# Optimization experiments

Measured on AMD Instinct MI355X. Metric: run time of the kernel, lower is better.

## Reference

```python
import math
import jax
import jax.numpy as jnp
from jax import lax

D_MODEL = 1024
BATCH = 4
SEQ = 4096
DEPTH = 4

GRID_W = 64
CTX_LEN = 256
N_MOD = 9
MACARON = 0.5
ALPHA = (2 * DEPTH) ** 0.25
BETA = (8 * DEPTH) ** -0.25
LN_EPS = 1e-5
RMS_EPS = 1e-6
F_TINY = 1e-20
FFN_HIDDEN = 2816

HG_DK = 128
HG_DV = 128
HG_HEADS = (D_MODEL // 2) // HG_DV
HG_K = HG_HEADS * HG_DK
HG_V = HG_HEADS * HG_DV
HG_CHUNK = 64
POOL_WINDOWS = (2, 4, 8, 16)
POOL_GROUPS = 4
POOL_WIDTH = D_MODEL // 2
POOL_GC = POOL_WIDTH // POOL_GROUPS
EVEN_SIZES = (HG_K, HG_V, HG_V, HG_K, HG_K, POOL_WIDTH)
EVEN_IN = sum(EVEN_SIZES)
EVEN_SPLITS = tuple(sum(EVEN_SIZES[:i + 1]) for i in range(len(EVEN_SIZES) - 1))
EVEN_MIX = HG_V + POOL_WIDTH

DA_HD = 64
DA_VD = 2 * DA_HD
DA_HEADS = D_MODEL // DA_VD
DA_QK = DA_HEADS * 2 * DA_HD
ODD_IN = 2 * DA_QK + DA_HEADS * DA_VD
ODD_MIX = DA_HEADS * DA_VD
Q_BLOCK = 128
ROPE_BASE = 10000.0
ROPE_AXIS = DA_HD // 2

N_EVEN = (DEPTH + 1) // 2
N_ODD = DEPTH // 2


def layer_norm(x, g, b):
    xf = x.astype(jnp.float32)
    mu = jnp.mean(xf, axis=-1, keepdims=True)
    xc = xf - mu
    var = jnp.mean(xc * xc, axis=-1, keepdims=True)
    y = xc * lax.rsqrt(var + LN_EPS) * g.astype(jnp.float32) + b.astype(jnp.float32)
    return y.astype(x.dtype)


def rms_norm(x, w):
    xf = x.astype(jnp.float32)
    y = xf * lax.rsqrt(jnp.mean(xf * xf, axis=-1, keepdims=True) + RMS_EPS)
    return (y * w.astype(jnp.float32)).astype(x.dtype)


def modulate(x, shift, scale):
    return x * (1.0 + scale) + shift


def swiglu(h, w_in, w_out):
    a, b = jnp.split(h @ w_in, 2, axis=-1)
    return (jax.nn.silu(a) * b) @ w_out


def ffn_substep(x, mods, w_in, w_out, g, b):
    shift, scale, gate = mods
    y = swiglu(modulate(x, shift, scale), w_in, w_out)
    return layer_norm(ALPHA * x + MACARON * gate * y, g, b)


def to_heads(a, hd):
    bsz, n, _ = a.shape
    return a.reshape(bsz, n, -1, hd).transpose(0, 2, 1, 3)


def from_heads(a):
    bsz, nh, n, hd = a.shape
    return a.transpose(0, 2, 1, 3).reshape(bsz, n, nh * hd)


def gla_chunk_scan(q, k, v, log_f, s0):
    bsz, nh, t, _ = q.shape
    dv = v.shape[-1]
    n = t // HG_CHUNK

    def to_chunks(a):
        return jnp.moveaxis(a.reshape(bsz, nh, n, HG_CHUNK, a.shape[-1]), 2, 0)

    causal = jnp.tril(jnp.ones((HG_CHUNK, HG_CHUNK), dtype=bool))

    def step(s, inp):
        qi, ki, vi, gi = inp
        b = jnp.cumsum(gi.astype(jnp.float32), axis=-2)
        diff = b[..., :, None, :] - b[..., None, :, :]
        decay = jnp.where(causal[:, :, None], jnp.exp(jnp.minimum(diff, 0.0)), 0.0)
        scores = jnp.einsum('bhtd,bhsd,bhtsd->bhts', qi, ki, decay)
        o = (jnp.einsum('bhts,bhsv->bhtv', scores, vi)
             + jnp.einsum('bhtd,bhdv->bhtv', qi * jnp.exp(b), s))
        b_last = b[..., -1:, :]
        s_new = (jnp.exp(b_last[..., 0, :])[..., None] * s
                 + jnp.einsum('bhsd,bhsv->bhdv', ki * jnp.exp(b_last - b), vi))
        return s_new, o

    s_fin, o = lax.scan(step, s0, (to_chunks(q), to_chunks(k), to_chunks(v), to_chunks(log_f)))
    o = jnp.moveaxis(o, 0, 2).reshape(bsz, nh, t, dv)
    return o, s_fin


def hgrn2_gates(f_raw, lb):
    z = to_heads(f_raw, HG_DK).astype(jnp.float32)
    lbh = lb.reshape(HG_HEADS, 1, HG_DK)
    f = lbh + (1.0 - lbh) * jax.nn.sigmoid(z)
    log_f = jnp.log(jnp.maximum(f, F_TINY))
    return log_f, 1.0 - f


def hgrn2_bidir(q_c, i_c, f_c, q_l, i_l, f_l, lb):
    flip = lambda a: jnp.flip(a, axis=2)
    bsz = q_c.shape[0]
    zero = jnp.zeros((bsz, HG_HEADS, HG_DK, HG_DV), jnp.float32)
    lf, k = hgrn2_gates(f_c[0], lb[0])
    o_cf, s_cf = gla_chunk_scan(q_c, k, i_c, lf, zero)
    lf, k = hgrn2_gates(f_l[0], lb[0])
    o_lf, _ = gla_chunk_scan(q_l, k, i_l, lf, s_cf)
    lf, k = hgrn2_gates(f_c[1], lb[1])
    o_cb, s_cb = gla_chunk_scan(flip(q_c), flip(k), flip(i_c), flip(lf), zero)
    lf, k = hgrn2_gates(f_l[1], lb[1])
    o_lb, _ = gla_chunk_scan(flip(q_l), flip(k), flip(i_l), flip(lf), s_cb)
    return o_cf + flip(o_cb), o_lf + flip(o_lb)


def multiscale_pool(u, pool_w, pool_scale):
    bsz, n, _ = u.shape
    uf = u.astype(jnp.float32)
    csum = jnp.concatenate([jnp.zeros((bsz, 1, POOL_WIDTH), jnp.float32), jnp.cumsum(uf, axis=1)], axis=1)
    pos = jnp.arange(n)
    groups = []
    for gi, w in enumerate(POOL_WINDOWS):
        lo = jnp.clip(pos - w // 2, 0, n)
        hi = jnp.clip(pos + (w - w // 2), 0, n)
        sl = slice(gi * POOL_GC, (gi + 1) * POOL_GC)
        win_sum = csum[:, hi, sl] - csum[:, lo, sl]
        count = (hi - lo).astype(jnp.float32)[None, :, None]
        groups.append(win_sum / count - uf[:, :, sl])
    pooled = jnp.stack(groups, axis=2)
    y = jnp.einsum('bngc,gcd->bngd', pooled, pool_w.astype(jnp.float32)).reshape(bsz, n, POOL_WIDTH)
    return (y * pool_scale.astype(jnp.float32)).astype(u.dtype)


def hgrn2_pool_mixer(h_lat, h_ctx, w_in, w_out, lb, norm_w, pool_w, pool_scale, need_ctx):
    def split(h):
        q, i, g, f_fw, f_bw, u = jnp.split(h @ w_in, EVEN_SPLITS, axis=-1)
        return to_heads(q, HG_DK) * HG_DK ** -0.5, to_heads(i, HG_DV), g, (f_fw, f_bw), u

    q_l, i_l, g_l, f_l, u_l = split(h_lat)
    q_c, i_c, g_c, f_c, u_c = split(h_ctx)
    o_c, o_l = hgrn2_bidir(q_c, i_c, f_c, q_l, i_l, f_l, lb)

    def readout(o, g, u):
        rec = from_heads(rms_norm(o, norm_w)).astype(u.dtype) * jax.nn.silu(g)
        return jnp.concatenate([rec, multiscale_pool(u, pool_w, pool_scale)], axis=-1) @ w_out

    y_lat = readout(o_l, g_l, u_l)
    y_ctx = readout(o_c, g_c, u_c) if need_ctx else None
    return y_lat, y_ctx


def axial_rope_tables(t):
    rows = t // GRID_W
    row = jnp.repeat(jnp.arange(rows, dtype=jnp.float32), GRID_W)
    col = jnp.tile(jnp.arange(GRID_W, dtype=jnp.float32), rows)
    inv_freq = ROPE_BASE ** (-jnp.arange(0, ROPE_AXIS, 2, dtype=jnp.float32) / ROPE_AXIS)
    ang_r = row[:, None] * inv_freq
    ang_c = col[:, None] * inv_freq
    ang = jnp.concatenate([ang_r, ang_r, ang_c, ang_c], axis=-1)
    return jnp.cos(ang), jnp.sin(ang)


def rotate_half(a):
    a1, a2 = jnp.split(a, 2, axis=-1)
    return jnp.concatenate([-a2, a1], axis=-1)


def apply_axial_rope(a, cos, sin):
    a_r, a_c = jnp.split(a, 2, axis=-1)
    return a * cos + jnp.concatenate([rotate_half(a_r), rotate_half(a_c)], axis=-1) * sin


def lambda_init(layer):
    return 0.8 - 0.6 * math.exp(-0.3 * layer)


def diff_attention_mixer(h_lat, h_ctx, w_in, w_out, lam_vec, sub_w, lam_init, need_ctx):
    bsz, t, _ = h_lat.shape

    def project(h):
        n = h.shape[1]
        q, k, v = jnp.split(h @ w_in, (DA_QK, 2 * DA_QK), axis=-1)
        q = q.reshape(bsz, n, DA_HEADS, 2, DA_HD).transpose(0, 2, 3, 1, 4) * DA_HD ** -0.5
        k = k.reshape(bsz, n, DA_HEADS, 2, DA_HD).transpose(0, 2, 3, 1, 4)
        return q, k, to_heads(v, DA_VD)

    q_l, k_l, v_l = project(h_lat)
    q_c, k_c, v_c = project(h_ctx)
    cos, sin = axial_rope_tables(t)
    q_l = apply_axial_rope(q_l, cos, sin).astype(h_lat.dtype)
    k_l = apply_axial_rope(k_l, cos, sin).astype(h_lat.dtype)
    lv = lam_vec.astype(jnp.float32)
    lam = jnp.exp(jnp.sum(lv[0] * lv[1])) - jnp.exp(jnp.sum(lv[2] * lv[3])) + lam_init

    def diff_attend(q, k, v):
        s = jnp.einsum('bhmqd,bhmkd->bhmqk', q, k).astype(jnp.float32)
        p = jax.nn.softmax(s, axis=-1)
        w = p[:, :, 0] - lam * p[:, :, 1]
        return jnp.einsum('bhqk,bhkv->bhqv', w.astype(v.dtype), v)

    k_all = jnp.concatenate([k_c, k_l], axis=3)
    v_all = jnp.concatenate([v_c, v_l], axis=2)
    n_blk = t // Q_BLOCK
    q_blocks = jnp.moveaxis(q_l.reshape(bsz, DA_HEADS, 2, n_blk, Q_BLOCK, DA_HD), 3, 0)
    o_l = lax.map(lambda qb: diff_attend(qb, k_all, v_all), q_blocks)
    o_l = jnp.moveaxis(o_l, 0, 2).reshape(bsz, DA_HEADS, t, DA_VD)

    def readout(o):
        return from_heads(rms_norm(o, sub_w) * (1.0 - lam_init)) @ w_out

    y_lat = readout(o_l)
    y_ctx = readout(diff_attend(q_c, k_c, v_c)) if need_ctx else None
    return y_lat, y_ctx


def setup_inputs(seed: int = 0) -> dict:
    key = jax.random.key(seed)
    ks = jax.random.split(key, 20)
    D = D_MODEL

    def nrm(k, shape, s):
        return jax.random.normal(k, shape, jnp.float32) * s

    return {
        'x': nrm(ks[0], (BATCH, SEQ, D), 1.0),
        'c': nrm(ks[1], (BATCH, D), 1.0),
        'ctx': nrm(ks[2], (BATCH, CTX_LEN, D), 1.0),
        'c_ctx': nrm(ks[3], (D,), 1.0),
        'w_ada': nrm(ks[4], (DEPTH, D, N_MOD * D), 0.5 * D ** -0.5),
        'b_ada': nrm(ks[5], (DEPTH, N_MOD * D), 0.02),
        'ln_g': 1.0 + nrm(ks[6], (DEPTH, 3, D), 0.02),
        'ln_b': nrm(ks[7], (DEPTH, 3, D), 0.02),
        'w_ffn_in': nrm(ks[8], (DEPTH, 2, D, 2 * FFN_HIDDEN), D ** -0.5),
        'w_ffn_out': nrm(ks[9], (DEPTH, 2, FFN_HIDDEN, D), BETA * FFN_HIDDEN ** -0.5),
        'w_in_even': nrm(ks[10], (N_EVEN, D, EVEN_IN), D ** -0.5),
        'w_out_even': nrm(ks[11], (N_EVEN, EVEN_MIX, D), BETA * EVEN_MIX ** -0.5),
        'hg_lb': nrm(ks[12], (N_EVEN, 2, HG_K), 0.5),
        'hg_norm_w': 1.0 + nrm(ks[13], (N_EVEN, HG_DV), 0.02),
        'pool_w': nrm(ks[14], (N_EVEN, POOL_GROUPS, POOL_GC, POOL_GC), POOL_GC ** -0.5),
        'pool_scale': 1.0 + nrm(ks[15], (N_EVEN, POOL_WIDTH), 0.1),
        'w_in_odd': nrm(ks[16], (N_ODD, D, ODD_IN), D ** -0.5),
        'w_out_odd': nrm(ks[17], (N_ODD, ODD_MIX, D), BETA * ODD_MIX ** -0.5),
        'da_lambda': nrm(ks[18], (N_ODD, 4, DA_HD), 0.1),
        'da_sub_w': 1.0 + nrm(ks[19], (N_ODD, DA_VD), 0.02),
    }


def reference(x, c, ctx, c_ctx, w_ada, b_ada, ln_g, ln_b, w_ffn_in, w_ffn_out,
              w_in_even, w_out_even, hg_lb, hg_norm_w, pool_w, pool_scale,
              w_in_odd, w_out_odd, da_lambda, da_sub_w):
    lb_soft = jax.nn.softmax(hg_lb.astype(jnp.float32), axis=0)
    lb_all = jnp.cumsum(lb_soft, axis=0) - lb_soft[0]
    c_act = jax.nn.silu(c)
# ... rest of the reference not shown
```

## Files before the change

kernel.hip:

```cpp
#include <hip/hip_runtime.h>
#include <hip/hip_cooperative_groups.h>
#include <cstdio>
namespace cg = cooperative_groups;

typedef __attribute__((ext_vector_type(8))) short bf16x8;
typedef __attribute__((ext_vector_type(4))) float f32x4;
typedef unsigned short u16;

#ifndef MULTI_LAUNCH
#define MULTI_LAUNCH 0
#endif

constexpr int D = 1024, NB = 4, SEQ = 4096, CTX = 256, FH = 2816;
constexpr int ML = NB * SEQ, MC = NB * CTX, MT = ML + MC;
constexpr int TK = CTX + SEQ;
constexpr int NCH = TK / 64;
constexpr float ALPHA = 1.6817928305074290f;
constexpr float LOG2E = 1.4426950408889634f;

constexpr size_t al256(size_t x) { return (x + 255) & ~(size_t)255; }
constexpr size_t OFF_WFI = 0;
constexpr size_t OFF_WFO = OFF_WFI + al256((size_t)4 * 2 * 5632 * 1024 * 2);
constexpr size_t OFF_WMI = OFF_WFO + al256((size_t)4 * 2 * 1024 * 2816 * 2);
constexpr size_t OFF_WMO = OFF_WMI + al256((size_t)4 * 3072 * 1024 * 2);
constexpr size_t OFF_WPL = OFF_WMO + al256((size_t)4 * 1024 * 1024 * 2);
constexpr size_t OFF_MODS = OFF_WPL + al256((size_t)2 * 4 * 128 * 128 * 2);
constexpr size_t OFF_LB = OFF_MODS + al256((size_t)4 * 5 * 9216 * 4);
constexpr size_t OFF_LAM = OFF_LB + al256((size_t)2 * 2 * 512 * 4);
constexpr size_t OFF_ROPE = OFF_LAM + 256;
constexpr size_t OFF_DEC = OFF_ROPE + al256((size_t)64 * 16 * 2 * 4);
constexpr size_t OFF_X = OFF_DEC + al256((size_t)32 * NCH * 128 * 4);
constexpr size_t OFF_H = OFF_X + al256((size_t)MT * 1024 * 4);
constexpr size_t OFF_PROJ = OFF_H + al256((size_t)MT * 1024 * 2);
constexpr size_t OFF_VT = OFF_PROJ + al256((size_t)MT * 3072 * 2);
constexpr size_t OFF_MIX = OFF_VT + al256((size_t)NB * 8 * 128 * TK * 2);
constexpr size_t OFF_POOLED = OFF_MIX + al256((size_t)MT * 1024 * 2);
constexpr size_t OFF_HID = OFF_POOLED + al256((size_t)MT * 512 * 2);
constexpr size_t OFF_Y = OFF_HID + al256((size_t)MT * FH * 2);
constexpr size_t OFF_END = OFF_Y + al256((size_t)MT * 1024 * 4);
constexpr size_t OFF_BAR = OFF_END;
constexpr size_t OFF_END2 = OFF_BAR + al256((size_t)3456 * 4);
constexpr size_t OFF_U = OFF_HID;
static_assert((size_t)32 * NCH * 16384 * 4 <= OFF_END - OFF_HID, "U alias too big");

struct P {
  const float *x, *c, *ctx, *c_ctx, *w_ada, *b_ada, *ln_g, *ln_b, *w_ffn_in, *w_ffn_out, *w_in_even, *w_out_even,
      *hg_lb, *hg_norm_w, *pool_w, *pool_scale, *w_in_odd, *w_out_odd, *da_lambda, *da_sub_w;
  float* out;
  char* ws;
};

__device__ __forceinline__ u16 f2bf(float f) {
  unsigned u = __float_as_uint(f);
  u += 0x7fffu + ((u >> 16) & 1u);
  return (u16)(u >> 16);
}
__device__ __forceinline__ float bf2f(u16 h) { return __uint_as_float(((unsigned)h) << 16); }
__device__ __forceinline__ unsigned pk2(float a, float b) { return (unsigned)f2bf(a) | ((unsigned)f2bf(b) << 16); }
__device__ __forceinline__ float sigm(float z) { return 1.f / (1.f + __expf(-z)); }
__device__ __forceinline__ float silu(float z) { return z / (1.f + __expf(-z)); }
__device__ __forceinline__ float ex2(float x) { return __builtin_amdgcn_exp2f(x); }
__device__ __forceinline__ void glds16(const void* g, void* l) {
  __builtin_amdgcn_global_load_lds((const unsigned*)g, (unsigned*)l, 16, 0, 0);
}
__device__ __forceinline__ int get_tid() { int t = threadIdx.x; asm volatile("" : "+v"(t)); return t; }
__device__ __forceinline__ int swz128(int row, int ch) { return row * 128 + ((ch ^ ((row >> 1) & 7)) << 4); }
__device__ __forceinline__ int swz256(int row, int ch) { return row * 256 + ((ch ^ (row & 15)) << 4); }
__device__ __forceinline__ f32x4 mfma16(bf16x8 a, bf16x8 b, f32x4 c) {
  return __builtin_amdgcn_mfma_f32_16x16x32_bf16(a, b, c, 0, 0, 0);
}
__device__ __forceinline__ float xor_sum(float v, int m) { return v + __shfl_xor(v, m, 64); }
__device__ __forceinline__ float xor_max(float v, int m) { return fmaxf(v, __shfl_xor(v, m, 64)); }
__device__ __forceinline__ void row_bpos(int row, int& b, int& pos) {
  if (row < ML) { b = row >> 12; pos = CTX + (row & 4095); }
  else { int r = row - ML; b = r >> 8; pos = r & 255; }
}
__device__ __forceinline__ int mod_row(int row) { return row < ML ? (row >> 12) : 4; }

constexpr int BM = 128, BN = 128, BK = 64;

template <class Epi>
__device__ __forceinline__ void gemm_tile(const u16* __restrict__ A, int lda, const u16* __restrict__ Bt, int ldb, int K,
                                          int m0, int n0, char* smem, const Epi& epi) {
  const int tid = get_tid(), lane = tid & 63, wid = tid >> 6, wr = wid >> 1, wc = wid & 1, fr = lane & 15, fq = lane >> 4;
  f32x4 acc[4][4];
#pragma unroll
  for (int m = 0; m < 4; ++m)
#pragma unroll
    for (int n = 0; n < 4; ++n) acc[m][n] = f32x4{0.f, 0.f, 0.f, 0.f};
  const int nk = K / BK;
  const u16* ga[4];
  const u16* gb[4];
#pragma unroll
  for (int i = 0; i < 4; ++i) {
    int q = tid + i * 256, row = q >> 3, ch = (q & 7) ^ ((row >> 1) & 7);
    ga[i] = A + (size_t)(m0 + row) * lda + ch * 8;
    gb[i] = Bt + (size_t)(n0 + row) * ldb + ch * 8;
  }
  __syncthreads();
#pragma unroll
  for (int i = 0; i < 4; ++i) {
    glds16(ga[i], smem + (tid + i * 256) * 16);
    glds16(gb[i], smem + 16384 + (tid + i * 256) * 16);
  }
  for (int kt = 0; kt < nk; ++kt) {
    __syncthreads();
    char* cur = smem + (kt & 1) * 32768;
    if (kt + 1 < nk) {
      char* nxt = smem + ((kt + 1) & 1) * 32768;
#pragma unroll
      for (int i = 0; i < 4; ++i) {
        glds16(ga[i] + (kt + 1) * BK, nxt + (tid + i * 256) * 16);
        glds16(gb[i] + (kt + 1) * BK, nxt + 16384 + (tid + i * 256) * 16);
      }
    }
#pragma unroll
    for (int ks = 0; ks < 2; ++ks) {
      bf16x8 a[4], b[4];
#pragma unroll
      for (int m = 0; m < 4; ++m) a[m] = *(const bf16x8*)(cur + swz128(wr * 64 + m * 16 + fr, ks * 4 + fq));
#pragma unroll
      for (int n = 0; n < 4; ++n) b[n] = *(const bf16x8*)(cur + 16384 + swz128(wc * 64 + n * 16 + fr, ks * 4 + fq));
#pragma unroll
      for (int m = 0; m < 4; ++m)
#pragma unroll
        for (int n = 0; n < 4; ++n) acc[m][n] = mfma16(b[n], a[m], acc[m][n]);
    }
  }
  epi(acc, m0 + wr * 64, n0 + wc * 64, fr, fq);
}

template <class Epi>
__device__ __forceinline__ void gemm_phase(const u16* A, int lda, const u16* Bt, int M, int N, int K, char* smem,
                                           const Epi& epi) {
  const int nM = M / BM, nN = N / BN, ntile = nM * nN;
  constexpr int WGM = 16;
  for (int t = blockIdx.x; t < ntile; t += gridDim.x) {
    int nig = WGM * nN, gid = t / nig, fm = gid * WGM, gsz = min(nM - fm, WGM);
    int pm = fm + (t % nig) % gsz, pn = (t % nig) / gsz;
    gemm_tile(A, lda, Bt, K, K, pm * BM, pn * BN, smem, epi);
  }
}

struct EpiSwiglu {
  u16* hid;
  __device__ __forceinline__ void operator()(f32x4 (&acc)[4][4], int rb, int cb, int fr, int fq) const {
#pragma unroll
    for (int m = 0; m < 4; ++m)
#pragma unroll
      for (int n = 0; n < 4; n += 2) {
        int row = rb + m * 16 + fr, hc = (cb >> 1) + (n >> 1) * 16 + fq * 4;
        uint2 v = {pk2(silu(acc[m][n][0]) * acc[m][n + 1][0], silu(acc[m][n][1]) * acc[m][n + 1][1]),
                   pk2(silu(acc[m][n][2]) * acc[m][n + 1][2], silu(acc[m][n][3]) * acc[m][n + 1][3])};
        *(uint2*)(hid + (size_t)row * FH + hc) = v;
      }
  }
};
struct EpiF32 {
  u16* y;
  __device__ __forceinline__ void operator()(f32x4 (&acc)[4][4], int rb, int cb, int fr, int fq) const {
#pragma unroll
    for (int m = 0; m < 4; ++m)
#pragma unroll
      for (int n = 0; n < 4; ++n)
        *(uint2*)(y + (size_t)(rb + m * 16 + fr) * D + cb + n * 16 + fq * 4) =
            uint2{pk2(acc[m][n][0], acc[m][n][1]), pk2(acc[m][n][2], acc[m][n][3])};
  }
};
struct EpiPool {
  u16* mix; const float* scale; int g;
  __device__ __forceinline__ void operator()(f32x4 (&acc)[4][4], int rb, int cb, int fr, int fq) const {
#pragma unroll
    for (int n = 0; n < 4; ++n) {
      int col = g * 128 + cb + n * 16 + fq * 4;
      float4 sc = *(const float4*)(scale + col);
#pragma unroll
      for (int m = 0; m < 4; ++m) {
        uint2 v = {pk2(acc[m][n][0] * sc.x, acc[m][n][1] * sc.y), pk2(acc[m][n][2] * sc.z, acc[m][n][3] * sc.w)};
        *(uint2*)(mix + (size_t)(rb + m * 16 + fr) * D + 512 + col) = v;
      }
    }
  }
};
__device__ __forceinline__ void store_vt(u16* vt, int nh, f32x4 (&acc)[4][4], int rb, int fcol0, int fr, int fq) {
#pragma unroll
  for (int m = 0; m < 4; ++m) {
    int row = rb + m * 16 + fr, b, pos;
    row_bpos(row, b, pos);
#pragma unroll
    for (int n = 0; n < 4; ++n) {
      int fc = fcol0 + n * 16 + fq * 4, h = fc >> 7, f = fc & 127;
      u16* o = vt + ((size_t)((b * nh + h) * 128 + f)) * TK + pos;
#pragma unroll
      for (int j = 0; j < 4; ++j) o[(size_t)j * TK] = f2bf(acc[m][n][j]);
    }
  }
}
struct EpiProjEven {
  u16* proj; u16* vt;
  __device__ __forceinline__ void operator()(f32x4 (&acc)[4][4], int rb, int cb, int fr, int fq) const {
    if (cb >= 512 && cb < 1024) { store_vt(vt, 4, acc, rb, cb - 512, fr, fq); return; }
    const float sc = (cb < 512) ? 0.08838834764831845f : 1.f;
#pragma unroll
    for (int m = 0; m < 4; ++m)
#pragma unroll
      for (int n = 0; n < 4; ++n) {
        uint2 v = {pk2(acc[m][n][0] * sc, acc[m][n][1] * sc), pk2(acc[m][n][2] * sc, acc[m][n][3] * sc)};
        *(uint2*)(proj + (size_t)(rb + m * 16 + fr) * 3072 + cb + n * 16 + fq * 4) = v;
      }
  }
};
struct EpiProjOdd {
  u16* proj; u16* vt; const float* rope;
  __device__ __forceinline__ void operator()(f32x4 (&acc)[4][4], int rb, int cb, int fr, int fq) const {
    if (cb >= 2048) { store_vt(vt, 8, acc, rb, cb - 2048, fr, fq); return; }
    const float sc = (cb < 1024) ? 0.125f * LOG2E : 1.f;
#pragma unroll
    for (int m = 0; m < 4; ++m) {
      int row = rb + m * 16 + fr;
      f32x4 v0 = acc[m][0], v1 = acc[m][1], v2 = acc[m][2], v3 = acc[m][3];
      if (row < ML) {
        int t = row & 4095, pr = t >> 6, pc = t & 63;
        const float* rr = rope + (pr * 16 + fq * 4) * 2;
        const float* rc = rope + (pc * 16 + fq * 4) * 2;
        float4 r0 = *(const float4*)rr, r1 = *(const float4*)(rr + 4), c0 = *(const float4*)rc, c1 = *(const float4*)(rc + 4);
        float cs[4] = {r0.x, r0.z, r1.x, r1.z}, sn[4] = {r0.y, r0.w, r1.y, r1.w};
        float cs2[4] = {c0.x, c0.z, c1.x, c1.z}, sn2[4] = {c0.y, c0.w, c1.y, c1.w};
#pragma unroll
        for (int j = 0; j < 4; ++j) {
          float a0 = v0[j] * cs[j] - v1[j] * sn[j], a1 = v1[j] * cs[j] + v0[j] * sn[j];
          float a2 = v2[j] * cs2[j] - v3[j] * sn2[j], a3 = v3[j] * cs2[j] + v2[j] * sn2[j];
          v0[j] = a0; v1[j] = a1; v2[j] = a2; v3[j] = a3;
        }
      }
      u16* o = proj + (size_t)row * 3072 + cb + fq * 4;
      *(uint2*)(o) = uint2{pk2(v0[0] * sc, v0[1] * sc), pk2(v0[2] * sc, v0[3] * sc)};
      *(uint2*)(o + 16) = uint2{pk2(v1[0] * sc, v1[1] * sc), pk2(v1[2] * sc, v1[3] * sc)};
      *(uint2*)(o + 32) = uint2{pk2(v2[0] * sc, v2[1] * sc), pk2(v2[2] * sc, v2[3] * sc)};
      *(uint2*)(o + 48) = uint2{pk2(v3[0] * sc, v3[1] * sc), pk2(v3[2] * sc, v3[3] * sc)};
    }
  }
};

__device__ __forceinline__ void convert_tile(const float* __restrict__ src, int K, int N, u16* __restrict__ dst, int tile,
                                             bool swiglu, char* smem) {
  float* t = (float*)smem;
  const int tid = get_tid();
  const int nN = N / 64, nt = tile % nN, kt = tile / nN, k0 = kt * 64, n0 = nt * 64;
  __syncthreads();
#pragma unroll
  for (int i = 0; i < 4; ++i) {
    int k = (tid >> 4) + 16 * i, n4 = (tid & 15) * 4;
    float4 v = *(const float4*)(src + (size_t)(k0 + k) * N + n0 + n4);
    t[k * 65 + n4] = v.x; t[k * 65 + n4 + 1] = v.y; t[k * 65 + n4 + 2] = v.z; t[k * 65 + n4 + 3] = v.w;
  }
  __syncthreads();
#pragma unroll
  for (int i = 0; i < 2; ++i) {
    int q = tid + i * 256, n = q >> 3, kc = (q & 7) * 8;
    int c = n0 + n, nr = c;
    if (swiglu) nr = (c < FH) ? (32 * (c >> 4) + (c & 15)) : (32 * ((c - FH) >> 4) + 16 + ((c - FH) & 15));
    uint4 o = {pk2(t[kc * 65 + n], t[(kc + 1) * 65 + n]), pk2(t[(kc + 2) * 65 + n], t[(kc + 3) * 65 + n]),
               pk2(t[(kc + 4) * 65 + n], t[(kc + 5) * 65 + n]), pk2(t[(kc + 6) * 65 + n], t[(kc + 7) * 65 + n])};
    *(uint4*)(dst + (size_t)nr * K + k0 + kc) = o;
  }
}

__device__ void phase_prep(const P& p, char* smem) {
  const int tid = get_tid();
  constexpr int N_ADA = 576, N_TR = 4 * 5248 + 32;
  for (int item = blockIdx.x; item < N_ADA + N_TR + 1; item += gridDim.x) {
    if (item < N_ADA) {
      float* act = (float*)smem;
      float* red = (float*)(smem + 20480);
      const int l = item / 144, cb = (item % 144) * 64;
      __syncthreads();
      for (int i = tid; i < 5120; i += 256) {
        int r = i >> 10, k = i & 1023;
        float v = r < 4 ? p.c[r * 1024 + k] : p.c_ctx[k];
        act[i] = silu(v);
      }
      __syncthreads();
      const int tx = tid & 63, kg = tid >> 6;
      float a0 = 0, a1 = 0, a2 = 0, a3 = 0, a4 = 0;
      const float* w = p.w_ada + ((size_t)l * 1024 + kg * 256) * 9216 + cb + tx;
#pragma unroll 8
      for (int k = 0; k < 256; ++k) {
        float wv = w[(size_t)k * 9216];
        int kk = kg * 256 + k;
        a0 += act[kk] * wv; a1 += act[1024 + kk] * wv; a2 += act[2048 + kk] * wv; a3 += act[3072 + kk] * wv;
        a4 += act[4096 + kk] * wv;
      }
      red[(kg * 5 + 0) * 64 + tx] = a0; red[(kg * 5 + 1) * 64 + tx] = a1; red[(kg * 5 + 2) * 64 + tx] = a2;
      red[(kg * 5 + 3) * 64 + tx] = a3; red[(kg * 5 + 4) * 64 + tx] = a4;
      __syncthreads();
      for (int i = tid; i < 320; i += 256) {
        int r = i >> 6, x = i & 63;
        float s = red[(0 * 5 + r) * 64 + x] + red[(1 * 5 + r) * 64 + x] + red[(2 * 5 + r) * 64 + x] + red[(3 * 5 + r) * 64 + x];
        ((float*)(p.ws + OFF_MODS))[(size_t)(l * 5 + r) * 9216 + cb + x] = s + p.b_ada[l * 9216 + cb + x];
      }
    } else if (item < N_ADA + N_TR) {
      int idx = item - N_ADA;
      if (idx < 4 * 5248) {
        int l = idx / 5248, r = idx % 5248;
        if (r < 2816) {
          int f = r / 1408, tile = r % 1408;
          convert_tile(p.w_ffn_in + (size_t)(l * 2 + f) * 1024 * 5632, 1024, 5632,
                       (u16*)(p.ws + OFF_WFI) + (size_t)(l * 2 + f) * 5632 * 1024, tile, true, smem);
        } else if (r < 4224) {
          int f = (r - 2816) / 704, tile = (r - 2816) % 704;
          convert_tile(p.w_ffn_out + (size_t)(l * 2 + f) * 2816 * 1024, 2816, 1024,
                       (u16*)(p.ws + OFF_WFO) + (size_t)(l * 2 + f) * 1024 * 2816, tile, false, smem);
        } else if (r < 4992) {
          const float* src = (l & 1) ? p.w_in_odd + (size_t)(l >> 1) * 1024 * 3072 : p.w_in_even + (size_t)(l >> 1) * 1024 * 3072;
          convert_tile(src, 1024, 3072, (u16*)(p.ws + OFF_WMI) + (size_t)l * 3072 * 1024, r - 4224, false, smem);
        } else {
          const float* src = (l & 1) ? p.w_out_odd + (size_t)(l >> 1) * 1024 * 1024 : p.w_out_even + (size_t)(l >> 1) * 1024 * 1024;
          convert_tile(src, 1024, 1024, (u16*)(p.ws + OFF_WMO) + (size_t)l * 1024 * 1024, r - 4992, false, smem);
        }
      } else {
        int i2 = idx - 4 * 5248, eg = i2 >> 2, tile = i2 & 3;
        convert_tile(p.pool_w + (size_t)eg * 128 * 128, 128, 128, (u16*)(p.ws + OFF_WPL) + (size_t)eg * 128 * 128, tile, false, smem);
      }
    } else {
      float* LB = (float*)(p.ws + OFF_LB);
      for (int i = tid; i < 1024; i += 256) {
        float a0 = p.hg_lb[i], a1 = p.hg_lb[1024 + i];
        float mx = fmaxf(a0, a1), e0 = __expf(a0 - mx), e1 = __expf(a1 - mx);
        LB[i] = 0.f;
        LB[1024 + i] = e1 / (e0 + e1);
      }
      if (tid < 2) {
        const float* lv = p.da_lambda + tid * 256;
        float s0 = 0, s1 = 0;
        for (int i = 0; i < 64; ++i) { s0 += lv[i] * lv[64 + i]; s1 += lv[128 + i] * lv[192 + i]; }
        float li = 0.8f - 0.6f * expf(-0.3f * (float)(2 * tid + 1));
        ((float*)(p.ws + OFF_LAM))[tid] = expf(s0) - expf(s1) + li;
      }
      float* rope = (float*)(p.ws + OFF_ROPE);
      for (int i = tid; i < 1024; i += 256) {
        int pos = i >> 4, fi = i & 15;
        float inv = exp2f(-(float)fi * (13.287712379549449f / 16.f));
        float ang = (float)pos * inv;
        float k = rintf(ang * 0.15915494309189535f);
        float r = fmaf(-k, 6.28125f, ang);
        r = fmaf(-k, 1.9353071795864769e-3f, r);
        rope[i * 2] = cosf(r);
        rope[i * 2 + 1] = sinf(r);
      }
    }
  }
}

__device__ void phase_rows(const P& p, int mode, int l, int sub, int M, bool final_out) {
  const int tid = get_tid(), lane = tid & 63, wid = tid >> 6;
  float* X = (float*)(p.ws + OFF_X);
  const u16* Y = (const u16*)(p.ws + OFF_Y);
  u16* H = (u16*)(p.ws + OFF_H);
  const float* MODS = (const float*)(p.ws + OFF_MODS);
  int nl, si;
  if (mode == 0) { nl = 0; si = 0; }
  else if (sub == 0) { nl = l; si = 3; }
  else if (sub == 1) { nl = l; si = 6; }
  else { nl = l + 1; si = 0; }
  const float gs = (sub == 1) ? 1.f : 0.5f;
  const float* lg = p.ln_g + (size_t)(l * 3 + sub) * D;
  const float* lbp = p.ln_b + (size_t)(l * 3 + sub) * D;
  for (int row0 = (blockIdx.x * 4 + wid) * 2; row0 < M; row0 += gridDim.x * 8) {
    const int mr = mod_row(row0);
    float v[2][16];
    if (mode == 0) {
#pragma unroll
      for (int r = 0; r < 2; ++r) {
        const int row = row0 + r;
        const float* src = row < ML ? p.x + (size_t)row * D : p.ctx + (size_t)(row - ML) * D;
#pragma unroll
        for (int i = 0; i < 4; ++i) {
          float4 t = *(const float4*)(src + i * 256 + lane * 4);
          v[r][i * 4] = t.x; v[r][i * 4 + 1] = t.y; v[r][i * 4 + 2] = t.z; v[r][i * 4 + 3] = t.w;
        }
      }
    } else {
      const float* gate = MODS + (size_t)(l * 5 + mr) * 9216 + (2 + 3 * sub) * 1024;
      float4 xv[2][4]; uint2 yv[2][4]; float4 gv[4];
#pragma unroll
      for (int r = 0; r < 2; ++r)
#pragma unroll
        for (int i = 0; i < 4; ++i) {
          int c = i * 256 + lane * 4;
          xv[r][i] = *(const float4*)(X + (size_t)(row0 + r) * D + c);
          yv[r][i] = *(const uint2*)(Y + (size_t)(row0 + r) * D + c);
        }
#pragma unroll
      for (int i = 0; i < 4; ++i) gv[i] = *(const float4*)(gate + i * 256 + lane * 4);
      float s[2] = {0.f, 0.f};
#pragma unroll
      for (int r = 0; r < 2; ++r)
#pragma unroll
        for (int i = 0; i < 4; ++i) {
          float y0 = bf2f((u16)(yv[r][i].x & 0xffff)), y1 = bf2f((u16)(yv[r][i].x >> 16));
          float y2 = bf2f((u16)(yv[r][i].y & 0xffff)), y3 = bf2f((u16)(yv[r][i].y >> 16));
          v[r][i * 4] = ALPHA * xv[r][i].x + gs * gv[i].x * y0; v[r][i * 4 + 1] = ALPHA * xv[r][i].y + gs * gv[i].y * y1;
          v[r][i * 4 + 2] = ALPHA * xv[r][i].z + gs * gv[i].z * y2; v[r][i * 4 + 3] = ALPHA * xv[r][i].w + gs * gv[i].w * y3;
          s[r] += v[r][i * 4] + v[r][i * 4 + 1] + v[r][i * 4 + 2] + v[r][i * 4 + 3];
        }
#pragma unroll
      for (int o = 1; o < 64; o <<= 1) { s[0] = xor_sum(s[0], o); s[1] = xor_sum(s[1], o); }
      float q[2] = {0.f, 0.f};
#pragma unroll
      for (int r = 0; r < 2; ++r) {
        const float mu = s[r] * (1.f / 1024.f);
#pragma unroll
        for (int i = 0; i < 16; ++i) { v[r][i] -= mu; q[r] += v[r][i] * v[r][i]; }
      }
#pragma unroll
      for (int o = 1; o < 64; o <<= 1) { q[0] = xor_sum(q[0], o); q[1] = xor_sum(q[1], o); }
#pragma unroll
      for (int i = 0; i < 4; ++i) {
        int c = i * 256 + lane * 4;
        float4 g4 = *(const float4*)(lg + c), b4 = *(const float4*)(lbp + c);
#pragma unroll
        for (int r = 0; r < 2; ++r) {
          const float rstd = rsqrtf(q[r] * (1.f / 1024.f) + 1e-5f);
          v[r][i * 4] = v[r][i * 4] * rstd * g4.x + b4.x; v[r][i * 4 + 1] = v[r][i * 4 + 1] * rstd * g4.y + b4.y;
          v[r][i * 4 + 2] = v[r][i * 4 + 2] * rstd * g4.z + b4.z; v[r][i * 4 + 3] = v[r][i * 4 + 3] * rstd * g4.w + b4.w;
        }
      }
    }
    if (final_out) {
#pragma unroll
      for (int r = 0; r < 2; ++r)
#pragma unroll
        for (int i = 0; i < 4; ++i)
          *(float4*)(p.out + (size_t)(row0 + r) * D + i * 256 + lane * 4) =
              float4{v[r][i * 4], v[r][i * 4 + 1], v[r][i * 4 + 2], v[r][i * 4 + 3]};
      continue;
    }
    const float* sh = MODS + (size_t)(nl * 5 + mr) * 9216 + si * 1024;
#pragma unroll
    for (int i = 0; i < 4; ++i) {
      int c = i * 256 + lane * 4;
      float4 s4 = *(const float4*)(sh + c), c4 = *(const float4*)(sh + 1024 + c);
#pragma unroll
      for (int r = 0; r < 2; ++r) {
        *(float4*)(X + (size_t)(row0 + r) * D + c) = float4{v[r][i * 4], v[r][i * 4 + 1], v[r][i * 4 + 2], v[r][i * 4 + 3]};
        uint2 hv = {pk2(v[r][i * 4] * (1.f + c4.x) + s4.x, v[r][i * 4 + 1] * (1.f + c4.y) + s4.y),
                    pk2(v[r][i * 4 + 2] * (1.f + c4.z) + s4.z, v[r][i * 4 + 3] * (1.f + c4.w) + s4.w)};
        *(uint2*)(H + (size_t)(row0 + r) * D + c) = hv;
      }
    }
  }
}

__device__ void phase_attn(const P& p, int l, char* smem) {
  const int tid = get_tid(), lane = tid & 63, w = tid >> 6, fr = lane & 15, fq = lane >> 4;
  const u16* PROJ = (const u16*)(p.ws + OFF_PROJ);
  const u16* VT = (const u16*)(p.ws + OFF_VT);
  u16* MIX = (u16*)(p.ws + OFF_MIX);
  const float lam = ((const float*)(p.ws + OFF_LAM))[l >> 1];
  const float lam_init = 0.8f - 0.6f * expf(-0.3f * (float)l);
  const float* subw = p.da_sub_w + (l >> 1) * 128;
  const int n_items = (l == 3) ? 2048 : 2176;
  for (int item = blockIdx.x; item < n_items; item += gridDim.x) {
    int b, h, qrow0, nkt;
    if (item < 2048) { b = item >> 9; h = (item >> 6) & 7; qrow0 = b * 4096 + (item & 63) * 64; nkt = 68; }
    else { int it = item - 2048; b = it >> 5; h = (it >> 2) & 7; qrow0 = ML + b * 256 + (it & 3) * 64; nkt = 4; }
    bf16x8 qf[2][2];
    {
      const u16* qp = PROJ + (size_t)(qrow0 + w * 16 + fr) * 3072 + h * 128 + fq * 8;
#pragma unroll
      for (int m = 0; m < 2; ++m)
#pragma unroll
        for (int ks = 0; ks < 2; ++ks) qf[m][ks] = *(const bf16x8*)(qp + m * 64 + ks * 32);
    }
    f32x4 O[2][8];
#pragma unroll
    for (int m = 0; m < 2; ++m)
#pragma unroll
      for (int v = 0; v < 8; ++v) O[m][v] = f32x4{0.f, 0.f, 0.f, 0.f};
    float mrun[2] = {-1e30f, -1e30f}, lsum[2] = {0.f, 0.f};
    const u16* vbase = VT + (size_t)((b * 8 + h) * 128) * TK;
    auto stage = [&](int kt, char* buf) {
      const int krow0 = kt < 4 ? ML + b * 256 + kt * 64 : b * 4096 + (kt - 4) * 64;
#pragma unroll
      for (int i = 0; i < 4; ++i) {
        int q = tid + i * 256;
        int key = q >> 4, ch = (q & 15) ^ (key & 15);
        glds16(PROJ + (size_t)(krow0 + key) * 3072 + 1024 + h * 128 + ch * 8, buf + q * 16);
        int dv = q >> 3, c2 = (q & 7) ^ ((dv >> 1) & 7);
        glds16(vbase + (size_t)dv * TK + kt * 64 + c2 * 8, buf + 16384 + q * 16);
      }
    };
    __syncthreads();
    stage(0, smem);
    for (int kt = 0; kt < nkt; ++kt) {
      __syncthreads();
      char* cur = smem + (kt & 1) * 32768;
      if (kt + 1 < nkt) stage(kt + 1, smem + ((kt + 1) & 1) * 32768);
      bf16x8 pb[2][2];
#pragma unroll
      for (int m = 0; m < 2; ++m) {
        f32x4 s[4];
#pragma unroll
        for (int sf = 0; sf < 4; ++sf) {
          s[sf] = f32x4{0.f, 0.f, 0.f, 0.f};
#pragma unroll
          for (int ks = 0; ks < 2; ++ks) {
            bf16x8 a = *(const bf16x8*)(cur + swz256(sf * 16 + fr, m * 8 + ks * 4 + fq));
            s[sf] = mfma16(a, qf[m][ks], s[sf]);
          }
        }
        float tm = -1e30f;
#pragma unroll
        for (int sf = 0; sf < 4; ++sf)
#pragma unroll
          for (int j = 0; j < 4; ++j) tm = fmaxf(tm, s[sf][j]);
        tm = xor_max(tm, 16); tm = xor_max(tm, 32);
        const float mn = fmaxf(mrun[m], tm), sc = ex2(mrun[m] - mn);
        mrun[m] = mn;
        float ps = 0.f;
#pragma unroll
        for (int sf = 0; sf < 4; ++sf)
#pragma unroll
          for (int j = 0; j < 4; ++j) { s[sf][j] = ex2(s[sf][j] - mn); ps += s[sf][j]; }
        lsum[m] = lsum[m] * sc + ps;
#pragma unroll
        for (int v = 0; v < 8; ++v) O[m][v] *= sc;
#pragma unroll
        for (int k2 = 0; k2 < 2; ++k2) {
          union { bf16x8 v; unsigned u[4]; } t;
          t.u[0] = pk2(s[2 * k2][0], s[2 * k2][1]); t.u[1] = pk2(s[2 * k2][2], s[2 * k2][3]);
          t.u[2] = pk2(s[2 * k2 + 1][0], s[2 * k2 + 1][1]); t.u[3] = pk2(s[2 * k2 + 1][2], s[2 * k2 + 1][3]);
          pb[m][k2] = t.v;
        }
      }
#pragma unroll
      for (int v = 0; v < 8; ++v) {
        const int dv = v * 16 + fr;
        union { bf16x8 v; uint2 u[2]; } a0, a1;
        a0.u[0] = *(const uint2*)(cur + 16384 + swz128(dv, (fq >> 1)) + (fq & 1) * 8);
        a0.u[1] = *(const uint2*)(cur + 16384 + swz128(dv, 2 + (fq >> 1)) + (fq & 1) * 8);
        a1.u[0] = *(const uint2*)(cur + 16384 + swz128(dv, 4 + (fq >> 1)) + (fq & 1) * 8);
        a1.u[1] = *(const uint2*)(cur + 16384 + swz128(dv, 6 + (fq >> 1)) + (fq & 1) * 8);
        O[0][v] = mfma16(a0.v, pb[0][0], O[0][v]);
        O[1][v] = mfma16(a0.v, pb[1][0], O[1][v]);
        O[0][v] = mfma16(a1.v, pb[0][1], O[0][v]);
        O[1][v] = mfma16(a1.v, pb[1][1], O[1][v]);
        if (v & 1) __builtin_amdgcn_sched_barrier(0);
      }
    }
    float l0 = xor_sum(xor_sum(lsum[0], 16), 32), l1 = xor_sum(xor_sum(lsum[1], 16), 32);
    const float i0 = 1.f / l0, i1 = lam / l1;
    float ssq = 0.f;
#pragma unroll
    for (int v = 0; v < 8; ++v)
#pragma unroll
      for (int j = 0; j < 4; ++j) { float o = O[0][v][j] * i0 - O[1][v][j] * i1; O[0][v][j] = o; ssq += o * o; }
    ssq = xor_sum(xor_sum(ssq, 16), 32);
    const float rs = rsqrtf(ssq * (1.f / 128.f) + 1e-6f) * (1.f - lam_init);
    u16* op = MIX + (size_t)(qrow0 + w * 16 + fr) * D + h * 128;
#pragma unroll
    for (int v = 0; v < 8; ++v) {
      int dv = v * 16 + fq * 4;
      float4 sw = *(const float4*)(subw + dv);
      uint2 o = {pk2(O[0][v][0] * rs * sw.x, O[0][v][1] * rs * sw.y), pk2(O[0][v][2] * rs * sw.z, O[0][v][3] * rs * sw.w)};
      *(uint2*)(op + dv) = o;
    }
  }
}

__device__ __forceinline__ void chunk_rows(int b, int cc_seq, int& row0, int& pos0) {
  if (cc_seq < 4) { row0 = ML + b * 256 + cc_seq * 64; pos0 = cc_seq * 64; }
  else { row0 = b * 4096 + (cc_seq - 4) * 64; pos0 = CTX + (cc_seq - 4) * 64; }
}
__device__ __forceinline__ int scan2tok(int c, int dir) {
  if (!dir) return c;
  return c < 4 ? 3 - c : 4 + 63 - (c - 4);
}

__device__ void hg_u_item(const P& p, int e, int item, char* smem) {
  const int tid = get_tid(), lane = tid & 63, wid = tid >> 6, wr = wid >> 1, wc = wid & 1, fr = lane & 15, fq = lane >> 4;
  const u16* PROJ = (const u16*)(p.ws + OFF_PROJ);
  const u16* IT = (const u16*)(p.ws + OFF_VT);
  float* U = (float*)(p.ws + OFF_U);
  float* DEC = (float*)(p.ws + OFF_DEC);
  const float* LB = (const float*)(p.ws + OFF_LB);
  const int c = item % NCH, seq = item / NCH, dir = seq & 1, h = (seq >> 1) & 3, b = seq >> 3;
  int row0, pos0;
  chunk_rows(b, scan2tok(c, dir), row0, pos0);
  float* tot = (float*)(smem + 16384);
  const int d = tid & 127, half = tid >> 7;
  const float lb = LB[(e * 2 + dir) * 512 + h * 128 + d];
  const u16* zp = PROJ + (size_t)row0 * 3072 + 1536 + dir * 512 + h * 128 + d;
  __syncthreads();
  float sum = 0.f;
#pragma unroll 8
  for (int i = 0; i < 32; ++i) {
    int tau = half * 32 + i, t = dir ? 63 - tau : tau;
    float f = lb + (1.f - lb) * sigm(bf2f(zp[(size_t)t * 3072]));
    sum += __logf(fmaxf(f, 1e-20f));
  }
  tot[half * 128 + d] = sum;
  __syncthreads();
  float rel = half ? 0.f : tot[128 + d];
#pragma unroll 8
  for (int i = 31; i >= 0; --i) {
    int tau = half * 32 + i, t = dir ? 63 - tau : tau;
    float f = lb + (1.f - lb) * sigm(bf2f(zp[(size_t)t * 3072]));
    float lf = __logf(fmaxf(f, 1e-20f));
    *(u16*)(smem + swz128(d, t >> 3) + (t & 7) * 2) = f2bf((1.f - f) * __expf(rel));
    rel += lf;
  }
  if (!half) DEC[(size_t)(seq * NCH + c) * 128 + d] = __expf(rel);
  __syncthreads();
  f32x4 acc[4][4];
#pragma unroll
  for (int m = 0; m < 4; ++m)
#pragma unroll
    for (int n = 0; n < 4; ++n) acc[m][n] = f32x4{0.f, 0.f, 0.f, 0.f};
  const u16* vb = IT + (size_t)((b * 4 + h) * 128) * TK + pos0;
#pragma unroll
  for (int ks = 0; ks < 2; ++ks) {
    bf16x8 a[4], bb[4];
#pragma unroll
    for (int m = 0; m < 4; ++m) a[m] = *(const bf16x8*)(vb + (size_t)(wr * 64 + m * 16 + fr) * TK + ks * 32 + fq * 8);
#pragma unroll
    for (int n = 0; n < 4; ++n) bb[n] = *(const bf16x8*)(smem + swz128(wc * 64 + n * 16 + fr, ks * 4 + fq));
#pragma unroll
    for (int m = 0; m < 4; ++m)
#pragma unroll
      for (int n = 0; n < 4; ++n) acc[m][n] = mfma16(a[m], bb[n], acc[m][n]);
  }
  float* up = U + (size_t)(seq * NCH + c) * 16384;
#pragma unroll
  for (int m = 0; m < 4; ++m)
#pragma unroll
    for (int n = 0; n < 4; ++n)
#pragma unroll
      for (int j = 0; j < 4; ++j) up[(wr * 64 + m * 16 + fq * 4 + j) * 128 + wc * 64 + n * 16 + fr] = acc[m][n][j];
}

__device__ void pool_item(const P& p, int item) {
  const int tid = get_tid();
  const u16* PROJ = (const u16*)(p.ws + OFF_PROJ);
  u16* PO = (u16*)(p.ws + OFF_POOLED);
  const int ch = tid * 2, g = ch >> 7, w = 2 << g;
  for (int i = 0; i < 32; ++i) {
    const int row = item * 32 + i;
    int base, n, pos;
    if (row < ML) { base = row & ~4095; n = 4096; pos = row & 4095; }
    else { base = ML + ((row - ML) & ~255); n = 256; pos = (row - ML) & 255; }
    const int lo = max(pos - w / 2, 0), hi = min(pos + w - w / 2, n);
    float s0 = 0.f, s1 = 0.f;
    for (int r = lo; r < hi; ++r) {
      unsigned v = *(const unsigned*)(PROJ + (size_t)(base + r) * 3072 + 2560 + ch);
      s0 += bf2f((u16)(v & 0xffff)); s1 += bf2f((u16)(v >> 16));
    }
    unsigned v = *(const unsigned*)(PROJ + (size_t)row * 3072 + 2560 + ch);
    const float ic = 1.f / (float)(hi - lo);
    *(unsigned*)(PO + (size_t)row * 512 + ch) = pk2(s0 * ic - bf2f((u16)(v & 0xffff)), s1 * ic - bf2f((u16)(v >> 16)));
  }
}

__device__ void hg_scan_item(const P& p, int item) {
  float* U = (float*)(p.ws + OFF_U);
  const float* DEC = (const float*)(p.ws + OFF_DEC);
  const int ei = item * 256 + get_tid(), seq = ei >> 14, vd = ei & 16383, d = vd & 127;
  float* up = U + (size_t)seq * NCH * 16384 + vd;
  const float* dp = DEC + (size_t)seq * NCH * 128 + d;
  float s = 0.f;
  for (int c0 = 0; c0 < NCH; c0 += 17) {
    float u[17], dd[17];
#pragma unroll
    for (int i = 0; i < 17; ++i) { u[i] = up[(size_t)(c0 + i) * 16384]; dd[i] = dp[(c0 + i) * 128]; }
#pragma unroll
    for (int i = 0; i < 17; ++i) { up[(size_t)(c0 + i) * 16384] = s; s = dd[i] * s + u[i]; }
  }
}

__device__ void hg_o_item(const P& p, int e, int item, char* smem) {
  const int tid = get_tid(), lane = tid & 63, w = tid >> 6, fr = lane & 15, fq = lane >> 4;
  const u16* PROJ = (const u16*)(p.ws + OFF_PROJ);
  const u16* IT = (const u16*)(p.ws + OFF_VT);
  const float* S = (const float*)(p.ws + OFF_U);
  const float* LB = (const float*)(p.ws + OFF_LB);
  u16* MIX = (u16*)(p.ws + OFF_MIX);
  const int tc = item % NCH, bh = item / NCH, h = bh & 3, b = bh >> 2;
  int row0, pos0;
  chunk_rows(b, tc, row0, pos0);
  char* qh = smem;
  char* kh = smem + 16384;
  char* vt = smem + 32768;
  float* eref = (float*)(smem + 49152);
  __syncthreads();
  {
    const u16* vb = IT + (size_t)((b * 4 + h) * 128) * TK + pos0;
#pragma unroll
    for (int i = 0; i < 4; ++i) {
      int q = tid + i * 256, dv = q >> 3, c2 = (q & 7) ^ ((dv >> 1) & 7);
      glds16(vb + (size_t)dv * TK + c2 * 8, vt + q * 16);
    }
  }
  f32x4 O[8];
#pragma unroll
  for (int v = 0; v < 8; ++v) O[v] = f32x4{0.f, 0.f, 0.f, 0.f};
  const int d = tid & 127, half = tid >> 7;
  for (int dir = 0; dir < 2; ++dir) {
    const int c = dir ? (tc < 4 ? 3 - tc : 4 + 63 - (tc - 4)) : tc;
    const int seq = (b * 4 + h) * 2 + dir;
    const float lb = LB[(e * 2 + dir) * 512 + h * 128 + d];
    const u16* zp = PROJ + (size_t)row0 * 3072 + 1536 + dir * 512 + h * 128 + d;
    const u16* qp = PROJ + (size_t)row0 * 3072 + h * 128 + d;
    if (dir) __syncthreads();
    float rel = 0.f;
    if (!half) {
#pragma unroll 8
      for (int tau = 31; tau >= 0; --tau) {
        int t = dir ? 63 - tau : tau;
        float f = lb + (1.f - lb) * sigm(bf2f(zp[(size_t)t * 3072]));
        float lf = __logf(fmaxf(f, 1e-20f));
        float q = bf2f(qp[(size_t)t * 3072]);
        int off = swz256(t, d >> 3) + (d & 7) * 2;
        *(u16*)(qh + off) = f2bf(q * __expf(rel));
        *(u16*)(kh + off) = f2bf((1.f - f) * __expf(-rel));
        rel -= lf;
      }
      eref[d] = __expf(-rel);
    } else {
#pragma unroll 8
      for (int tau = 32; tau < 64; ++tau) {
        int t = dir ? 63 - tau : tau;
        float f = lb + (1.f - lb) * sigm(bf2f(zp[(size_t)t * 3072]));
        float lf = __logf(fmaxf(f, 1e-20f));
        float q = bf2f(qp[(size_t)t * 3072]);
        rel += lf;
        int off = swz256(t, d >> 3) + (d & 7) * 2;
        *(u16*)(qh + off) = f2bf(q * __expf(rel));
        *(u16*)(kh + off) = f2bf((1.f - f) * __expf(-rel));
      }
    }
    __syncthreads();
    bf16x8 qf[4];
#pragma unroll
    for (int ks = 0; ks < 4; ++ks) qf[ks] = *(const bf16x8*)(qh + swz256(w * 16 + fr, ks * 4 + fq));
    f32x4 s[4];
#pragma unroll
    for (int sf = 0; sf < 4; ++sf) {
      s[sf] = f32x4{0.f, 0.f, 0.f, 0.f};
#pragma unroll
      for (int ks = 0; ks < 4; ++ks) {
        bf16x8 a = *(const bf16x8*)(kh + swz256(sf * 16 + fr, ks * 4 + fq));
        s[sf] = mfma16(a, qf[ks], s[sf]);
      }
    }
    const int tq = w * 16 + fr;
#pragma unroll
    for (int sf = 0; sf < 4; ++sf)
#pragma unroll
      for (int j = 0; j < 4; ++j) {
        int ss = sf * 16 + fq * 4 + j;
        bool keep = dir ? (ss >= tq) : (ss <= tq);
        s[sf][j] = keep ? s[sf][j] : 0.f;
      }
    bf16x8 pb[2];
#pragma unroll
    for (int k2 = 0; k2 < 2; ++k2) {
      union { bf16x8 v; unsigned u[4]; } t;
      t.u[0] = pk2(s[2 * k2][0], s[2 * k2][1]); t.u[1] = pk2(s[2 * k2][2], s[2 * k2][3]);
      t.u[2] = pk2(s[2 * k2 + 1][0], s[2 * k2 + 1][1]); t.u[3] = pk2(s[2 * k2 + 1][2], s[2 * k2 + 1][3]);
      pb[k2] = t.v;
    }
#pragma unroll
    for (int v = 0; v < 8; ++v)
#pragma unroll
      for (int k2 = 0; k2 < 2; ++k2) {
        const int dv = v * 16 + fr;
        union { bf16x8 v; uint2 u[2]; } a;
        a.u[0] = *(const uint2*)(vt + swz128(dv, k2 * 4 + (fq >> 1)) + (fq & 1) * 8);
        a.u[1] = *(const uint2*)(vt + swz128(dv, k2 * 4 + 2 + (fq >> 1)) + (fq & 1) * 8);
        O[v] = mfma16(a.v, pb[k2], O[v]);
      }
    const float* sp = S + (size_t)(seq * NCH + c) * 16384;
#pragma unroll
    for (int ks = 0; ks < 4; ++ks) {
      union { bf16x8 v; u16 h[8]; unsigned u[4]; } qq, qs;
      qq.v = qf[ks];
      const float* er = eref + ks * 32 + fq * 8;
#pragma unroll
      for (int i = 0; i < 4; ++i) qs.u[i] = pk2(bf2f(qq.h[2 * i]) * er[2 * i], bf2f(qq.h[2 * i + 1]) * er[2 * i + 1]);
#pragma unroll
      for (int v = 0; v < 8; ++v) {
        const float* g = sp + (v * 16 + fr) * 128 + ks * 32 + fq * 8;
        float4 x0 = *(const float4*)g, x1 = *(const float4*)(g + 4);
        union { bf16x8 v; unsigned u[4]; } a;
        a.u[0] = pk2(x0.x, x0.y); a.u[1] = pk2(x0.z, x0.w); a.u[2] = pk2(x1.x, x1.y); a.u[3] = pk2(x1.z, x1.w);
        O[v] = mfma16(a.v, qs.v, O[v]);
      }
    }
  }
  float ssq = 0.f;
#pragma unroll
  for (int v = 0; v < 8; ++v)
#pragma unroll
    for (int j = 0; j < 4; ++j) ssq += O[v][j] * O[v][j];
  ssq = xor_sum(xor_sum(ssq, 16), 32);
  const float rs = rsqrtf(ssq * (1.f / 128.f) + 1e-6f);
  const int row = row0 + w * 16 + fr;
  const float* nw = p.hg_norm_w + e * 128;
#pragma unroll
  for (int v = 0; v < 8; ++v) {
    int dv = v * 16 + fq * 4;
    uint2 gv = *(const uint2*)(PROJ + (size_t)row * 3072 + 1024 + h * 128 + dv);
    float4 n4 = *(const float4*)(nw + dv);
// ... 183 lines not shown
```

Before: 7.737 ms.

## Use hardware bf16 pack, finer adaLN tiling, lazy softmax rescale, sliding-window pooling

Replaces the software round-to-nearest bf16 pack with a vector convert builtin. Splits the adaLN modulation GEMV into more, narrower work items with batched weight loads. In attention, the running max and O/lsum rescale are updated only when some lane's new max exceeds the old by more than 6 (in log2 units), which skips the rescale multiplies but lets exponent values grow up to 2^6. Pooling switches from recomputing each window sum to a running sliding-window sum, trading per-row loops for incremental updates with some float accumulation drift.

```diff
diff --git a/kernel.hip b/kernel.hip
--- a/kernel.hip
+++ b/kernel.hip
@@ -50,13 +50,15 @@
   char* ws;
 };
 
-__device__ __forceinline__ u16 f2bf(float f) {
-  unsigned u = __float_as_uint(f);
-  u += 0x7fffu + ((u >> 16) & 1u);
-  return (u16)(u >> 16);
-}
+typedef __attribute__((ext_vector_type(2))) __bf16 bf16v2;
+typedef __attribute__((ext_vector_type(2))) float f32v2;
+__device__ __forceinline__ unsigned pk2(float a, float b) {
+  f32v2 v = {a, b};
+  bf16v2 r = __builtin_convertvector(v, bf16v2);
+  return *(unsigned*)&r;
+}
+__device__ __forceinline__ u16 f2bf(float f) { return (u16)(pk2(f, 0.f) & 0xffffu); }
 __device__ __forceinline__ float bf2f(u16 h) { return __uint_as_float(((unsigned)h) << 16); }
-__device__ __forceinline__ unsigned pk2(float a, float b) { return (unsigned)f2bf(a) | ((unsigned)f2bf(b) << 16); }
 __device__ __forceinline__ float sigm(float z) { return 1.f / (1.f + __expf(-z)); }
 __device__ __forceinline__ float silu(float z) { return z / (1.f + __expf(-z)); }
 __device__ __forceinline__ float ex2(float x) { return __builtin_amdgcn_exp2f(x); }
@@ -268,12 +270,12 @@
 
 __device__ void phase_prep(const P& p, char* smem) {
   const int tid = get_tid();
-  constexpr int N_ADA = 576, N_TR = 4 * 5248 + 32;
+  constexpr int N_ADA = 1152, N_TR = 4 * 5248 + 32;
   for (int item = blockIdx.x; item < N_ADA + N_TR + 1; item += gridDim.x) {
     if (item < N_ADA) {
       float* act = (float*)smem;
       float* red = (float*)(smem + 20480);
-      const int l = item / 144, cb = (item % 144) * 64;
+      const int l = item / 288, cb = (item % 288) * 32;
       __syncthreads();
       for (int i = tid; i < 5120; i += 256) {
         int r = i >> 10, k = i & 1023;
@@ -281,23 +283,29 @@
         act[i] = silu(v);
       }
       __syncthreads();
-      const int tx = tid & 63, kg = tid >> 6;
+      const int tx = tid & 31, kg = tid >> 5;
       float a0 = 0, a1 = 0, a2 = 0, a3 = 0, a4 = 0;
-      const float* w = p.w_ada + ((size_t)l * 1024 + kg * 256) * 9216 + cb + tx;
-#pragma unroll 8
-      for (int k = 0; k < 256; ++k) {
-        float wv = w[(size_t)k * 9216];
-        int kk = kg * 256 + k;
-        a0 += act[kk] * wv; a1 += act[1024 + kk] * wv; a2 += act[2048 + kk] * wv; a3 += act[3072 + kk] * wv;
-        a4 += act[4096 + kk] * wv;
-      }
-      red[(kg * 5 + 0) * 64 + tx] = a0; red[(kg * 5 + 1) * 64 + tx] = a1; red[(kg * 5 + 2) * 64 + tx] = a2;
-      red[(kg * 5 + 3) * 64 + tx] = a3; red[(kg * 5 + 4) * 64 + tx] = a4;
+      const float* w = p.w_ada + ((size_t)l * 1024 + kg * 128) * 9216 + cb + tx;
+      for (int k0 = 0; k0 < 128; k0 += 16) {
+        float wv[16];
+#pragma unroll
+        for (int k = 0; k < 16; ++k) wv[k] = w[(size_t)(k0 + k) * 9216];
+#pragma unroll
+        for (int k = 0; k < 16; ++k) {
+          int kk = kg * 128 + k0 + k;
+          a0 += act[kk] * wv[k]; a1 += act[1024 + kk] * wv[k]; a2 += act[2048 + kk] * wv[k]; a3 += act[3072 + kk] * wv[k];
+          a4 += act[4096 + kk] * wv[k];
+        }
+      }
+      red[(kg * 5 + 0) * 32 + tx] = a0; red[(kg * 5 + 1) * 32 + tx] = a1; red[(kg * 5 + 2) * 32 + tx] = a2;
+      red[(kg * 5 + 3) * 32 + tx] = a3; red[(kg * 5 + 4) * 32 + tx] = a4;
       __syncthreads();
-      for (int i = tid; i < 320; i += 256) {
-        int r = i >> 6, x = i & 63;
-        float s = red[(0 * 5 + r) * 64 + x] + red[(1 * 5 + r) * 64 + x] + red[(2 * 5 + r) * 64 + x] + red[(3 * 5 + r) * 64 + x];
-        ((float*)(p.ws + OFF_MODS))[(size_t)(l * 5 + r) * 9216 + cb + x] = s + p.b_ada[l * 9216 + cb + x];
+      if (tid < 160) {
+        int r = tid >> 5, x = tid & 31;
+        float sacc = 0.f;
+#pragma unroll
+        for (int g8 = 0; g8 < 8; ++g8) sacc += red[(g8 * 5 + r) * 32 + x];
+        ((float*)(p.ws + OFF_MODS))[(size_t)(l * 5 + r) * 9216 + cb + x] = sacc + p.b_ada[l * 9216 + cb + x];
       }
     } else if (item < N_ADA + N_TR) {
       int idx = item - N_ADA;
@@ -516,16 +524,20 @@
 #pragma unroll
           for (int j = 0; j < 4; ++j) tm = fmaxf(tm, s[sf][j]);
         tm = xor_max(tm, 16); tm = xor_max(tm, 32);
-        const float mn = fmaxf(mrun[m], tm), sc = ex2(mrun[m] - mn);
-        mrun[m] = mn;
+        if (__any(tm - mrun[m] > 6.f)) {
+          const float mn = fmaxf(mrun[m], tm), sc = ex2(mrun[m] - mn);
+          mrun[m] = mn;
+          lsum[m] *= sc;
+#pragma unroll
+          for (int v = 0; v < 8; ++v) O[m][v] *= sc;
+        }
+        const float mn = mrun[m];
         float ps = 0.f;
 #pragma unroll
         for (int sf = 0; sf < 4; ++sf)
 #pragma unroll
           for (int j = 0; j < 4; ++j) { s[sf][j] = ex2(s[sf][j] - mn); ps += s[sf][j]; }
-        lsum[m] = lsum[m] * sc + ps;
-#pragma unroll
-        for (int v = 0; v < 8; ++v) O[m][v] *= sc;
+        lsum[m] += ps;
 #pragma unroll
         for (int k2 = 0; k2 < 2; ++k2) {
           union { bf16x8 v; unsigned u[4]; } t;
@@ -644,21 +656,39 @@
   const int tid = get_tid();
   const u16* PROJ = (const u16*)(p.ws + OFF_PROJ);
   u16* PO = (u16*)(p.ws + OFF_POOLED);
-  const int ch = tid * 2, g = ch >> 7, w = 2 << g;
-  for (int i = 0; i < 32; ++i) {
-    const int row = item * 32 + i;
-    int base, n, pos;
-    if (row < ML) { base = row & ~4095; n = 4096; pos = row & 4095; }
-    else { base = ML + ((row - ML) & ~255); n = 256; pos = (row - ML) & 255; }
-    const int lo = max(pos - w / 2, 0), hi = min(pos + w - w / 2, n);
-    float s0 = 0.f, s1 = 0.f;
+  const int ch = tid * 2, g = ch >> 7, hw = 1 << g;
+  const int row0 = item * 32;
+  int base, n, pos0;
+  if (row0 < ML) { base = row0 & ~4095; n = 4096; pos0 = row0 & 4095; }
+  else { base = ML + ((row0 - ML) & ~255); n = 256; pos0 = (row0 - ML) & 255; }
+  const u16* up = PROJ + (size_t)base * 3072 + 2560 + ch;
+  float s0 = 0.f, s1 = 0.f;
+  {
+    const int lo = max(pos0 - hw, 0), hi = min(pos0 + hw, n);
     for (int r = lo; r < hi; ++r) {
-      unsigned v = *(const unsigned*)(PROJ + (size_t)(base + r) * 3072 + 2560 + ch);
-      s0 += bf2f((u16)(v & 0xffff)); s1 += bf2f((u16)(v >> 16));
-    }
-    unsigned v = *(const unsigned*)(PROJ + (size_t)row * 3072 + 2560 + ch);
-    const float ic = 1.f / (float)(hi - lo);
-    *(unsigned*)(PO + (size_t)row * 512 + ch) = pk2(s0 * ic - bf2f((u16)(v & 0xffff)), s1 * ic - bf2f((u16)(v >> 16)));
+      unsigned v = *(const unsigned*)(up + (size_t)r * 3072);
+      s0 += __uint_as_float(v << 16); s1 += __uint_as_float(v & 0xffff0000u);
+    }
+  }
+  for (int i0 = 0; i0 < 32; i0 += 16) {
+    unsigned ce[16], en[16], le[16];
+#pragma unroll
+    for (int i = 0; i < 16; ++i) {
+      const int pos = pos0 + i0 + i;
+      ce[i] = *(const unsigned*)(up + (size_t)pos * 3072);
+      en[i] = (pos + hw < n) ? *(const unsigned*)(up + (size_t)(pos + hw) * 3072) : 0u;
+      le[i] = (pos - hw >= 0) ? *(const unsigned*)(up + (size_t)(pos - hw) * 3072) : 0u;
+    }
+#pragma unroll
+    for (int i = 0; i < 16; ++i) {
+      const int pos = pos0 + i0 + i;
+      const int lo = max(pos - hw, 0), hi = min(pos + hw, n);
+      const float ic = 1.f / (float)(hi - lo);
+      *(unsigned*)(PO + (size_t)(base + pos) * 512 + ch) =
+          pk2(s0 * ic - __uint_as_float(ce[i] << 16), s1 * ic - __uint_as_float(ce[i] & 0xffff0000u));
+      s0 += __uint_as_float(en[i] << 16) - __uint_as_float(le[i] << 16);
+      s1 += __uint_as_float(en[i] & 0xffff0000u) - __uint_as_float(le[i] & 0xffff0000u);
+    }
   }
 }
 
```

After: 7.229 ms. -6.6%, faster.
